# Optimization experiments

Measured on AMD Instinct MI355X. Metric: run time of the kernel, lower is better.

The kernel has to match this reference:

```python
"""Hybrid bidirectional encoder trunk: interleaved chunked gMLP spatial-gating mixer and banded
windowed grouped-query attention with per-head sink logits and a shared T5 relative-position bias.
Each layer is followed by a gated MLP with a centred depthwise convolution over positions.

Inputs:
  x_prompt (BATCH, SEQ, D_MODEL), x_sample (DEC_BATCH, DEC_SEQ, D_MODEL), plus weights.
Outputs:
  (y_prompt (BATCH, SEQ, D_MODEL), y_sample (DEC_BATCH, DEC_SEQ, D_MODEL)), both produced by the
  same DEPTH layers with the same parameter arrays.
"""
import jax, jax.numpy as jnp
from jax import lax
import numpy as np

D_MODEL = 2048
BATCH = 2
SEQ = 8192
DEPTH = 4
DEC_BATCH = 2
DEC_SEQ = 4096

N_MIXERS = 2
N_A_LAYERS = (DEPTH + 1) // 2
N_B_LAYERS = DEPTH // 2
CHUNK = 128
A_WIDTH = D_MODEL
A_GROUPS = 8
A_GROUP_DIM = A_WIDTH // A_GROUPS
HEAD_DIM = 128
N_HEADS = D_MODEL // HEAD_DIM
N_KV_HEADS = 4
Q_PER_KV = N_HEADS // N_KV_HEADS
WINDOW = 128
BLOCK = 128
N_BUCKETS = 32
MAX_DISTANCE = 128
D_FF = ((8 * D_MODEL // 3) + 255) // 256 * 256
CONV_WIDTH = 3
EPS = 1e-6


def rmsnorm(x, g):
    xf = x.astype(jnp.float32)
    y = xf * lax.rsqrt(jnp.mean(xf * xf, axis=-1, keepdims=True) + EPS)
    return (y * g.astype(jnp.float32)).astype(x.dtype)


def _relative_bucket(rel):
    """T5 bidirectional bucket of (key_pos - query_pos); static integer array."""
    half = N_BUCKETS // 2
    max_exact = half // 2
    ret = (rel > 0).astype(np.int32) * half
    n = np.abs(rel)
    nf = np.maximum(n, 1).astype(np.float32)
    large = max_exact + (np.log(nf / max_exact) / np.log(MAX_DISTANCE / max_exact)
                         * (half - max_exact)).astype(np.int32)
    large = np.minimum(large, half - 1)
    return (ret + np.where(n < max_exact, n, large)).astype(np.int32)


def _band_bucket_mask(n_blocks, seq_len):
    """bucket (BLOCK, 3*BLOCK) and validity mask (n_blocks, BLOCK, 3*BLOCK) for banded blocks."""
    a = np.arange(BLOCK)[:, None]
    c = np.arange(3 * BLOCK)[None, :]
    rel = c - BLOCK - a
    bucket = _relative_bucket(rel)
    in_window = np.abs(rel) <= WINDOW
    key_pos = np.arange(n_blocks)[:, None, None] * BLOCK + (c - BLOCK)[None]
    mask = (key_pos >= 0) & (key_pos < seq_len) & in_window[None]
    return bucket, mask


def mixer_a(h, w_in, b_in, v_norm, w_s, b_s, w_out):
    """Chunked gMLP spatial gating: u * (W_s v + b) per channel group within 128-token chunks."""
    B, S, _ = h.shape
    nc = S // CHUNK
    z = jax.nn.gelu(h @ w_in + b_in)
    u, v = jnp.split(z, 2, axis=-1)
    v = rmsnorm(v, v_norm).reshape(B, nc, CHUNK, A_GROUPS, A_GROUP_DIM)
    s = jnp.einsum('gpq,bnqgc->bnpgc', w_s, v) + b_s.T[None, None, :, :, None]
    y = u * s.reshape(B, S, A_WIDTH)
    return y @ w_out


def mixer_b(h, rel_bias, w_qkv, sink, w_out):
    """Windowed GQA (|i-j| <= WINDOW) in banded 128-blocks, T5 relative bias, per-head sink."""
    B, S, _ = h.shape
    nb = S // BLOCK
    qkv = h @ w_qkv
    q, k, v = jnp.split(qkv, [N_HEADS * HEAD_DIM, (N_HEADS + N_KV_HEADS) * HEAD_DIM], axis=-1)
    q = q.reshape(B, nb, BLOCK, N_KV_HEADS, Q_PER_KV, HEAD_DIM)

    def windows(t):
        t = t.reshape(B, S, N_KV_HEADS, HEAD_DIM)
        tp = jnp.pad(t, ((0, 0), (BLOCK, BLOCK), (0, 0), (0, 0)))
        tp = tp.reshape(B, nb + 2, BLOCK, N_KV_HEADS, HEAD_DIM)
        return jnp.concatenate([tp[:, :-2], tp[:, 1:-1], tp[:, 2:]], axis=2)

    kw, vw = windows(k), windows(v)
    bucket, mask = _band_bucket_mask(nb, S)
    bias = rel_bias.astype(jnp.float32)[bucket]
    bias = bias.transpose(2, 0, 1).reshape(N_KV_HEADS, Q_PER_KV, BLOCK, 3 * BLOCK)
    logits = jnp.einsum('bnqkgd,bnckd->bnkgqc', q, kw,
                        preferred_element_type=jnp.float32) * (HEAD_DIM ** -0.5) + bias
    logits = jnp.where(mask[None, :, None, None], logits, -jnp.inf)
    sink_l = sink.astype(jnp.float32).reshape(N_KV_HEADS, Q_PER_KV, 1, 1)
    m = jnp.maximum(jnp.max(logits, axis=-1, keepdims=True), sink_l)
    p = jnp.exp(logits - m)
    denom = jnp.sum(p, axis=-1, keepdims=True) + jnp.exp(sink_l - m)
    p = (p / denom).astype(vw.dtype)
    o = jnp.einsum('bnkgqc,bnckd->bnqkgd', p, vw).reshape(B, S, N_HEADS * HEAD_DIM)
    return o @ w_out


def conv_ffn(h, w_in, conv_w, conv_b, w_out):
    """Gated MLP with centred depthwise conv (width 3) between up-projection and activation."""
    z = h @ w_in
    zp = jnp.pad(z, ((0, 0), (1, 1), (0, 0)))
    z = zp[:, :-2] * conv_w[0] + zp[:, 1:-1] * conv_w[1] + zp[:, 2:] * conv_w[2] + conv_b
    g, u = jnp.split(z, 2, axis=-1)
    return (jax.nn.silu(g) * u) @ w_out


def trunk(x, rel_bias, mix_norm, ffn_norm, final_norm,
          a_w_in, a_b_in, a_v_norm, a_w_s, a_b_s, a_w_out,
          b_w_qkv, b_sink, b_w_out,
          f_w_in, f_conv_w, f_conv_b, f_w_out):
    for i in range(DEPTH):
        h = rmsnorm(x, mix_norm[i])
        j = i // N_MIXERS
        if i % N_MIXERS == 0:
            x = x + mixer_a(h, a_w_in[j], a_b_in[j], a_v_norm[j], a_w_s[j], a_b_s[j], a_w_out[j])
        else:
            x = x + mixer_b(h, rel_bias, b_w_qkv[j], b_sink[j], b_w_out[j])
        h = rmsnorm(x, ffn_norm[i])
        x = x + conv_ffn(h, f_w_in[i], f_conv_w[i], f_conv_b[i], f_w_out[i])
    return rmsnorm(x, final_norm)


def setup_inputs(seed: int = 0) -> dict:
    key = jax.random.key(seed)
    ks = jax.random.split(key, 20)
    f32 = jnp.float32

    def nrm(k, shape, scale):
        return jax.random.normal(k, shape, f32) * scale

    qkv_dim = (N_HEADS + 2 * N_KV_HEADS) * HEAD_DIM
    return {
        "x_prompt": nrm(ks[0], (BATCH, SEQ, D_MODEL), 1.0),
        "x_sample": nrm(ks[1], (DEC_BATCH, DEC_SEQ, D_MODEL), 1.0),
        "rel_bias": nrm(ks[2], (N_BUCKETS, N_HEADS), 0.5),
        "mix_norm": 1.0 + nrm(ks[3], (DEPTH, D_MODEL), 0.02),
        "ffn_norm": 1.0 + nrm(ks[4], (DEPTH, D_MODEL), 0.02),
        "final_norm": 1.0 + nrm(ks[5], (D_MODEL,), 0.02),
        "a_w_in": nrm(ks[6], (N_A_LAYERS, D_MODEL, 2 * A_WIDTH), D_MODEL ** -0.5),
        "a_b_in": nrm(ks[7], (N_A_LAYERS, 2 * A_WIDTH), 0.02),
        "a_v_norm": 1.0 + nrm(ks[8], (N_A_LAYERS, A_WIDTH), 0.02),
        "a_w_s": nrm(ks[9], (N_A_LAYERS, A_GROUPS, CHUNK, CHUNK), CHUNK ** -0.5),
        "a_b_s": 1.0 + nrm(ks[10], (N_A_LAYERS, A_GROUPS, CHUNK), 0.02),
        "a_w_out": nrm(ks[11], (N_A_LAYERS, A_WIDTH, D_MODEL), A_WIDTH ** -0.5),
        "b_w_qkv": nrm(ks[12], (N_B_LAYERS, D_MODEL, qkv_dim), D_MODEL ** -0.5),
        "b_sink": nrm(ks[13], (N_B_LAYERS, N_HEADS), 0.5),
        "b_w_out": nrm(ks[14], (N_B_LAYERS, N_HEADS * HEAD_DIM, D_MODEL), (N_HEADS * HEAD_DIM) ** -0.5),
        "f_w_in": nrm(ks[15], (DEPTH, D_MODEL, 2 * D_FF), D_MODEL ** -0.5),
        "f_conv_w": nrm(ks[16], (DEPTH, CONV_WIDTH, 2 * D_FF), CONV_WIDTH ** -0.5),
        "f_conv_b": nrm(ks[17], (DEPTH, 2 * D_FF), 0.02),
        "f_w_out": nrm(ks[18], (DEPTH, D_FF, D_MODEL), D_FF ** -0.5),
    }


def reference(x_prompt, x_sample, rel_bias, mix_norm, ffn_norm, final_norm,
              a_w_in, a_b_in, a_v_norm, a_w_s, a_b_s, a_w_out,
              b_w_qkv, b_sink, b_w_out,
              f_w_in, f_conv_w, f_conv_b, f_w_out):
    y_prompt = trunk(x_prompt, rel_bias, mix_norm, ffn_norm, final_norm,
                     a_w_in, a_b_in, a_v_norm, a_w_s, a_b_s, a_w_out,
                     b_w_qkv, b_sink, b_w_out,
                     f_w_in, f_conv_w, f_conv_b, f_w_out)
    y_sample = trunk(x_sample, rel_bias, mix_norm, ffn_norm, final_norm,
                     a_w_in, a_b_in, a_v_norm, a_w_s, a_b_s, a_w_out,
                     b_w_qkv, b_sink, b_w_out,
                     f_w_in, f_conv_w, f_conv_b, f_w_out)
    return (y_prompt, y_sample)
```

## Files before the change

### kernel.hip

```cpp
#include <hip/hip_runtime.h>
#include <hip/hip_cooperative_groups.h>
#include <cstdio>
#include <cstdint>
namespace cg = cooperative_groups;
#ifndef MK_COOP
#define MK_COOP 1
#endif
namespace pg8 {
#define PG8_LAS __attribute__((address_space(3)))
typedef unsigned short bf16_t;
typedef short bf16x8 __attribute__((ext_vector_type(8)));
typedef float f32x4 __attribute__((ext_vector_type(4)));
typedef unsigned u32x4 __attribute__((ext_vector_type(4)));
constexpr int BM = 256, BK = 64, HALF = 128, HTB = HALF * BK * 2  , STAGE_BYTES = 8 * HTB, NXCD = 8, WGM = 4;

__host__ __device__ __forceinline__ int lds_byte(int r, int c) { const int st = (r >> 4) * 2 + (c >> 5), rr = r & 15, cc = c & 31, ob = rr * 64 + cc * 2; return st * 1024 + (ob ^ (((ob >> 9) & 1) << 5)); }
__host__ __device__ __forceinline__ void stage_rc(int b, int& R, int& C) { const int st = b / 1024, sb = b % 1024, swz = sb ^ (((sb >> 9) & 1) << 5); R = (st >> 1) * 16 + swz / 64; C = (st & 1) * 32 + (swz % 64) / 2; }
__host__ __device__ __forceinline__ int perm32(int rho) { const int n = rho >> 4, i = rho & 15; return 8 * (i >> 2) + 4 * n + (i & 3); }

struct Unit { int pm, pn; };
struct Gemm { const bf16_t* A; const bf16_t* Bt; int M, N, K; };

struct StaticOrder {
    int nM, nN, nwg, G, c;
    __host__ __device__ void init(int M, int N, int G_, int c_) { nM = M / BM; nN = N / BM; nwg = nM * nN; G = G_; c = c_; }
    __host__ __device__ bool next(int i, Unit& u) const {
        const long L = (long)i * G + c; if (L >= nwg) return false;
        int wgid = (int)L; { const int q = nwg / NXCD, r = nwg % NXCD, xcd = wgid % NXCD, off = wgid / NXCD; wgid = (xcd < r ? xcd * (q + 1) : r * (q + 1) + (xcd - r) * q) + off; }
        const int nig = WGM * nN, gid = wgid / nig, fm = gid * WGM, gsz = (nM - fm) < WGM ? (nM - fm) : WGM;
        u.pm = fm + ((wgid % nig) % gsz); u.pn = (wgid % nig) / gsz; return true;
    }
    __device__ __forceinline__ void a_ready(const Unit&) const {}
    __device__ __forceinline__ void done(const Unit&) const {}
};

__device__ __forceinline__ unsigned cvt_pk_bf16(float lo, float hi) { unsigned r; asm volatile("v_cvt_pk_bf16_f32 %0, %1, %2" : "=v"(r) : "v"(lo), "v"(hi)); return r; }

constexpr int MROWS = 24576;
constexpr float NORM_EPS = 1e-6f;
typedef unsigned long long stat_t;
constexpr float STAT_SCALE = 16777216.0f, STAT_INV = 1.0f / 16777216.0f;
__device__ __forceinline__ stat_t stat_fix(float ss) { return (stat_t)(ss * STAT_SCALE + 0.5f); }
__device__ __forceinline__ float rstd2048(const stat_t* rs, int row) { return rsqrtf((float)rs[row] * (STAT_INV / 2048.0f) + NORM_EPS); }
__device__ __forceinline__ float gelu_tanh(float x) {
    const float t = x * (1.5957691216057308f + 0.07135481627f * x * x);
    const float e = __builtin_amdgcn_exp2f(-1.4426950408889634f * t);
    return x * __builtin_amdgcn_rcpf(1.0f + e);
}
__device__ __forceinline__ bf16_t f2bf_rne(float f) { return (bf16_t)(cvt_pk_bf16(f, 0.f) & 0xffffu); }

struct EpiGeluUV {
    static constexpr bool PERM = true, AFTER_DRAIN = false, APERM = true;
    const stat_t* rs; const float* bias; bf16_t* U; bf16_t* VT; stat_t* rsv;
    __device__ __forceinline__ void operator()(const f32x4 (&acc)[2][2][4][2], const Unit& u, int wr, int wc, int fr_, int fq_) const {
        int fr = fr_, fq = fq_; asm volatile("" : "+v"(fr), "+v"(fq));
        typedef unsigned u32x2v __attribute__((ext_vector_type(2)));
        const int rowb = u.pm * BM + wr * 64 + 4 * fr, colt = u.pn * BM, cl = wc * 32 + 8 * fq;
        f32x4 bv[2][2];
#pragma unroll
        for (int bj = 0; bj < 2; ++bj)
#pragma unroll
            for (int n = 0; n < 2; ++n) bv[bj][n] = *(const f32x4*)(bias + colt + bj * HALF + cl + 4 * n);
        const bool isV = u.pn >= 8;
        float rr[2][4];
#pragma unroll
        for (int ai = 0; ai < 2; ++ai)
#pragma unroll
            for (int m = 0; m < 4; ++m) rr[ai][m] = rstd2048(rs, rowb + ai * HALF + m);
#pragma unroll
        for (int ai = 0; ai < 2; ++ai) {
            float ss[4] = {0.f, 0.f, 0.f, 0.f};
#pragma unroll
            for (int bj = 0; bj < 2; ++bj) {
                float v[4][8];
#pragma unroll
                for (int m = 0; m < 4; ++m)
#pragma unroll
                    for (int n = 0; n < 2; ++n)
#pragma unroll
                        for (int j = 0; j < 4; ++j) v[m][4 * n + j] = gelu_tanh(acc[ai][bj][m][n][j] * rr[ai][m] + bv[bj][n][j]);
                if (!isV) {
#pragma unroll
                    for (int m = 0; m < 4; ++m) {
                        u32x4 w; w.x = cvt_pk_bf16(v[m][0], v[m][1]); w.y = cvt_pk_bf16(v[m][2], v[m][3]); w.z = cvt_pk_bf16(v[m][4], v[m][5]); w.w = cvt_pk_bf16(v[m][6], v[m][7]);
                        *(u32x4*)(U + (size_t)(rowb + ai * HALF + m) * 2048 + colt + bj * HALF + cl) = w; }
                } else {
                    const int c0 = colt - 2048 + bj * HALF + cl, row = rowb + ai * HALF;
                    bf16_t* vp = VT + ((size_t)(row >> 7) * 2048 + c0) * 128 + (row & 127);
#pragma unroll
                    for (int j = 0; j < 8; ++j) {
                        u32x2v w; w.x = cvt_pk_bf16(v[0][j], v[1][j]); w.y = cvt_pk_bf16(v[2][j], v[3][j]);
                        *(u32x2v*)(vp + (size_t)j * 128) = w;
#pragma unroll
                        for (int m = 0; m < 4; ++m) ss[m] += v[m][j] * v[m][j];
                    }
                }
            }
            if (isV) {
#pragma unroll
                for (int m = 0; m < 4; ++m) { float s = ss[m]; s += __shfl_xor(s, 16); s += __shfl_xor(s, 32); if (fq == 0) atomicAdd(rsv + rowb + ai * HALF + m, stat_fix(s)); }
            }
        }
    }
};
struct EpiResid {
    static constexpr bool PERM = true, AFTER_DRAIN = false, APERM = false;
    bf16_t* XB; stat_t* rs_next;
    __device__ __forceinline__ void operator()(const f32x4 (&acc)[2][2][4][2], const Unit& u, int wr, int wc, int fr, int fq) const {
        const int row0 = u.pm * BM + wr * 64 + fr, col0 = u.pn * BM + wc * 32 + 8 * fq;
        u32x4 xv[2][4][2];
#pragma unroll
        for (int ai = 0; ai < 2; ++ai)
#pragma unroll
            for (int m = 0; m < 4; ++m)
#pragma unroll
                for (int bj = 0; bj < 2; ++bj) xv[ai][m][bj] = *(const u32x4*)(XB + (size_t)(row0 + ai * HALF + m * 16) * 2048 + col0 + bj * HALF);
#pragma unroll
        for (int ai = 0; ai < 2; ++ai)
#pragma unroll
            for (int m = 0; m < 4; ++m) {
                const int row = row0 + ai * HALF + m * 16; bf16_t* p = XB + (size_t)row * 2048 + col0; float ss = 0.f;
#pragma unroll
                for (int bj = 0; bj < 2; ++bj) {
                    u32x4 w;
#pragma unroll
                    for (int k = 0; k < 4; ++k) {
                        const float lo = __uint_as_float(xv[ai][m][bj][k] << 16) + acc[ai][bj][m][k >> 1][(k & 1) * 2], hi = __uint_as_float(xv[ai][m][bj][k] & 0xffff0000u) + acc[ai][bj][m][k >> 1][(k & 1) * 2 + 1];
                        const unsigned pk = cvt_pk_bf16(lo, hi); w[k] = pk;
                        const float rl = __uint_as_float(pk << 16), rh = __uint_as_float(pk & 0xffff0000u);
                        ss += rl * rl + rh * rh;
                    }
                    *(u32x4*)(p + bj * HALF) = w;
                }
                ss += __shfl_xor(ss, 16); ss += __shfl_xor(ss, 32); if (fq == 0) atomicAdd(rs_next + row, stat_fix(ss));
            }
    }
};
struct EpiQKV {
    static constexpr bool PERM = true, AFTER_DRAIN = false, APERM = true;
    const stat_t* rs; bf16_t* Q; bf16_t* Kb; bf16_t* VT; float qscale;
    __device__ __forceinline__ void operator()(const f32x4 (&acc)[2][2][4][2], const Unit& u, int wr, int wc, int fr_, int fq_) const {
        int fr = fr_, fq = fq_; asm volatile("" : "+v"(fr), "+v"(fq));
        typedef unsigned u32x2v __attribute__((ext_vector_type(2)));
        const int rowb = u.pm * BM + wr * 64 + 4 * fr, colt = u.pn * BM, cl = wc * 32 + 8 * fq;
        const bool isq = u.pn < 8;
        const unsigned long long ob = (unsigned long long)(isq ? Q : Kb);
        bf16_t* obase = (bf16_t*)(((unsigned long long)(unsigned)__builtin_amdgcn_readfirstlane((int)(ob >> 32)) << 32) | (unsigned)__builtin_amdgcn_readfirstlane((int)ob));
        const int oldc = isq ? 2048 : 512, ocol = isq ? colt : colt - 2048;
        float rr[2][4];
#pragma unroll
        for (int ai = 0; ai < 2; ++ai)
#pragma unroll
            for (int m = 0; m < 4; ++m) { rr[ai][m] = rstd2048(rs, rowb + ai * HALF + m); if (isq) rr[ai][m] *= qscale; }
#pragma unroll
        for (int ai = 0; ai < 2; ++ai)
#pragma unroll
            for (int bj = 0; bj < 2; ++bj) {
                if (u.pn < 10) {
#pragma unroll
                    for (int m = 0; m < 4; ++m) {
                        const f32x4 v0 = acc[ai][bj][m][0] * rr[ai][m], v1 = acc[ai][bj][m][1] * rr[ai][m]; const int row = rowb + ai * HALF + m;
                        u32x4 w; w.x = cvt_pk_bf16(v0[0], v0[1]); w.y = cvt_pk_bf16(v0[2], v0[3]); w.z = cvt_pk_bf16(v1[0], v1[1]); w.w = cvt_pk_bf16(v1[2], v1[3]);
                        *(u32x4*)(obase + (size_t)row * oldc + ocol + bj * HALF + cl) = w; }
                } else {
                    bf16_t* vp = VT + (size_t)(colt - 2560 + bj * HALF + cl) * MROWS + rowb + ai * HALF;
#pragma unroll
                    for (int n = 0; n < 2; ++n)
#pragma unroll
                        for (int j = 0; j < 4; ++j) {
                            u32x2v w; w.x = cvt_pk_bf16(acc[ai][bj][0][n][j] * rr[ai][0], acc[ai][bj][1][n][j] * rr[ai][1]); w.y = cvt_pk_bf16(acc[ai][bj][2][n][j] * rr[ai][2], acc[ai][bj][3][n][j] * rr[ai][3]);
                            *(u32x2v*)(vp + (size_t)(4 * n + j) * MROWS) = w; }
                }
            }
    }
};
__device__ __forceinline__ float dpp_shr1(float old, float v) { return __builtin_bit_cast(float, __builtin_amdgcn_update_dpp(__builtin_bit_cast(int, old), __builtin_bit_cast(int, v), 0x111, 0xf, 0xf, false)); }
__device__ __forceinline__ float dpp_shl1(float old, float v) { return __builtin_bit_cast(float, __builtin_amdgcn_update_dpp(__builtin_bit_cast(int, old), __builtin_bit_cast(int, v), 0x101, 0xf, 0xf, false)); }
__device__ __forceinline__ float fma_s(float a, float b, float c) { float d; asm("v_fma_f32 %0, %1, %2, %3" : "=v"(d) : "v"(a), "v"(b), "v"(c)); return d; }
__device__ __forceinline__ float silu_f(float g) { return g * __builtin_amdgcn_rcpf(1.0f + __builtin_amdgcn_exp2f(-1.4426950408889634f * g)); }
struct EpiConvGate {
    static constexpr bool PERM = true, AFTER_DRAIN = false, APERM = true;
    static constexpr int DFF_ = 5632, NZ_ = 11264;
    const stat_t* rs; const float* cw; const float* cb; bf16_t* ACT; float* HZ; PG8_LAS unsigned char* xch;
    __device__ __forceinline__ void operator()(const f32x4 (&acc)[2][2][4][2], const Unit& u, int wr, int wc, int fr_, int fq_) const {
        typedef unsigned u32x2v __attribute__((ext_vector_type(2)));
        int fr = fr_, fq = fq_; asm volatile("" : "+v"(fr), "+v"(fq));
        f32x4 z[2][2][4][2];
        const int rowb = u.pm * BM + wr * 64 + 4 * fr;
#pragma unroll
        for (int ai = 0; ai < 2; ++ai)
#pragma unroll
            for (int m = 0; m < 4; ++m) { const float r = rstd2048(rs, rowb + ai * HALF + m);
#pragma unroll
                for (int bj = 0; bj < 2; ++bj)
#pragma unroll
                    for (int n = 0; n < 2; ++n) z[ai][bj][m][n] = acc[ai][bj][m][n] * r; }
        PG8_LAS f32x4* X4 = (PG8_LAS f32x4*)xch;
#define XIDX(wr_, ai_, fl_) ((((((wr_) * 4 + wc) * 2 + (ai_)) * 2 + (fl_)) * 4 + fq) * 4)
#pragma unroll
        for (int ai = 0; ai < 2; ++ai) {
            if (fr == 0) {
#pragma unroll
                for (int bj = 0; bj < 2; ++bj)
#pragma unroll
                    for (int n = 0; n < 2; ++n) X4[XIDX(wr, ai, 0) + bj * 2 + n] = z[ai][bj][0][n]; }
            if (fr == 15) {
#pragma unroll
                for (int bj = 0; bj < 2; ++bj)
#pragma unroll
                    for (int n = 0; n < 2; ++n) X4[XIDX(wr, ai, 1) + bj * 2 + n] = z[ai][bj][3][n]; }
        }
        {   const int hcol = u.pn * BM + wc * 32 + 8 * fq;
            if (wr == 0 && fr == 0) {
#pragma unroll
                for (int m = 0; m < 2; ++m)
#pragma unroll
                    for (int bj = 0; bj < 2; ++bj)
#pragma unroll
                        for (int n = 0; n < 2; ++n) *(f32x4*)(HZ + (size_t)(u.pm * 4 + m) * NZ_ + hcol + bj * HALF + 4 * n) = z[0][bj][m][n]; }
            if (wr == 1 && fr == 15) {
#pragma unroll
                for (int m = 2; m < 4; ++m)
#pragma unroll
                    for (int bj = 0; bj < 2; ++bj)
#pragma unroll
                        for (int n = 0; n < 2; ++n) *(f32x4*)(HZ + (size_t)(u.pm * 4 + m) * NZ_ + hcol + bj * HALF + 4 * n) = z[1][bj][m][n]; }
        }
        asm volatile("s_waitcnt lgkmcnt(0)" ::: "memory"); __builtin_amdgcn_s_barrier(); asm volatile("" ::: "memory");
        const int ch0 = u.pn * HALF + wc * 32 + 8 * fq;
// ... 19 lines not shown
                    const f32x2 g0 = PAIR(z[ai][0][0][n]), g1 = PAIR(z[ai][0][1][n]), g2 = PAIR(z[ai][0][2][n]), g3 = PAIR(z[ai][0][3][n]);
                    const f32x2 u0 = PAIR(z[ai][1][0][n]), u1 = PAIR(z[ai][1][1][n]), u2 = PAIR(z[ai][1][2][n]), u3 = PAIR(z[ai][1][3][n]);
                    const f32x2 pBg2 = PAIR(pBg), nBg2 = PAIR(nBg), pBu2 = PAIR(pBu), nBu2 = PAIR(nBu);
                    f32x2 pg, ng, pu, nu;
                    pg.x = dpp_shr1(pBg2.x, g3.x); pg.y = dpp_shr1(pBg2.y, g3.y); ng.x = dpp_shl1(nBg2.x, g0.x); ng.y = dpp_shl1(nBg2.y, g0.y);
                    pu.x = dpp_shr1(pBu2.x, u3.x); pu.y = dpp_shr1(pBu2.y, u3.y); nu.x = dpp_shl1(nBu2.x, u0.x); nu.y = dpp_shl1(nBu2.y, u0.y);
                    const f32x2 A0 = PAIR(w0g), A1 = PAIR(w1g), A2 = PAIR(w2g), AB = PAIR(bg), C0 = PAIR(w0u), C1 = PAIR(w1u), C2 = PAIR(w2u), CB = PAIR(bu);
                    f32x2 G[4], U[4];
                    G[0] = A0 * pg + (A1 * g0 + (A2 * g1 + AB)); G[1] = A0 * g0 + (A1 * g1 + (A2 * g2 + AB)); G[2] = A0 * g1 + (A1 * g2 + (A2 * g3 + AB)); G[3] = A0 * g2 + (A1 * g3 + (A2 * ng + AB));
                    U[0] = C0 * pu + (C1 * u0 + (C2 * u1 + CB)); U[1] = C0 * u0 + (C1 * u1 + (C2 * u2 + CB)); U[2] = C0 * u1 + (C1 * u2 + (C2 * u3 + CB)); U[3] = C0 * u2 + (C1 * u3 + (C2 * nu + CB));
#pragma unroll
                    for (int m = 0; m < 4; ++m) {
                        const f32x2 t = G[m] * (-1.4426950408889634f);
                        f32x2 e; e.x = __builtin_amdgcn_exp2f(t.x); e.y = __builtin_amdgcn_exp2f(t.y);
                        const f32x2 d = e + 1.0f;
                        f32x2 r; r.x = __builtin_amdgcn_rcpf(d.x); r.y = __builtin_amdgcn_rcpf(d.y);
                        const f32x2 q = (G[m] * U[m]) * r;
                        o[m][2 * h] = q.x; o[m][2 * h + 1] = q.y;
                    }
#undef PAIR
                }
#pragma unroll
                for (int m = 0; m < 4; ++m) { ow[m][2 * n] = cvt_pk_bf16(o[m][0], o[m][1]); ow[m][2 * n + 1] = cvt_pk_bf16(o[m][2], o[m][3]); }
            }
#pragma unroll
            for (int m = 0; m < 4; ++m) { u32x4 w; w.x = ow[m][0]; w.y = ow[m][1]; w.z = ow[m][2]; w.w = ow[m][3];
                *(u32x4*)(ACT + (size_t)(rowb + ai * HALF + m) * DFF_ + ch0) = w; }
            asm volatile("" ::: "memory");
        }
#undef XIDX
    }
};

template <class Epi, class Sched, bool ALIGN_EPI = false, bool SP2 = false>
__device__ __forceinline__ void gemm_phase(PG8_LAS unsigned char* lds, const Gemm g, const Sched& S, const Epi& E) {
    int tid_ = threadIdx.x; asm volatile("" : "+v"(tid_)); const int tid = tid_, wid = __builtin_amdgcn_readfirstlane(tid >> 6), lane = tid & 63, wr = wid >> 2, wc = wid & 3, fr = lane & 15, fq = lane >> 4;
    const int K = g.K, nt = K / BK;
    unsigned voffA[2], voffB[2];
#pragma unroll
    for (int i = 0; i < 2; ++i) { int R, C; stage_rc(tid * 16 + i * 8192, R, C); const int Rb = Epi::PERM ? ((R & ~31) + perm32(R & 31)) : R;
        const int Ra = Epi::APERM ? ((R & ~63) + ((R & 15) << 2) + ((R >> 4) & 3)) : R;
        voffA[i] = (unsigned)(Ra * K + C) * 2u; voffB[i] = (unsigned)(Rb * K + C) * 2u; }
    const size_t kstep = (size_t)(BK * 2);
    const size_t hstep = (size_t)HALF * K * 2;
    const size_t tstep = 2 * hstep;
    const unsigned ldsw = (unsigned)wid * 1024u;
    const int aoff = lds_byte(wr * 64 + fr, fq * 8), boff = lds_byte(wc * 32 + fr, fq * 8);
#define PG8_SA(b, h) (((b) * 2 + (h)) * HTB)
#define PG8_SB(b, h) ((4 + (b) * 2 + (h)) * HTB)
#define PG8_STAGE(bufoff, gbase, voff) do { _Pragma("unroll") for (int _i = 0; _i < 2; ++_i) \
        __builtin_amdgcn_global_load_lds((const unsigned*)((const char*)(gbase) + (voff)[_i]), (PG8_LAS unsigned*)(lds + (bufoff) + ldsw + _i * 8192), 16, 0, 0); } while (0)
#define PG8_LDA(dst, b, h) do { _Pragma("unroll") for (int m = 0; m < 4; ++m) _Pragma("unroll") for (int k = 0; k < 2; ++k) dst[m][k] = *(const PG8_LAS bf16x8*)(lds + PG8_SA(b, h) + aoff + m * 2048 + k * 1024); } while (0)
#define PG8_LDB(dst, b, h) do { _Pragma("unroll") for (int n = 0; n < 2; ++n) _Pragma("unroll") for (int k = 0; k < 2; ++k) dst[n][k] = *(const PG8_LAS bf16x8*)(lds + PG8_SB(b, h) + boff + n * 2048 + k * 1024); } while (0)
#define PG8_MMA(ai, bj, At, Bt) do { __builtin_amdgcn_s_setprio(1); _Pragma("unroll") for (int m = 0; m < 4; ++m) _Pragma("unroll") for (int n = 0; n < 2; ++n) _Pragma("unroll") for (int k = 0; k < 2; ++k) \
        acc[ai][bj][m][n] = __builtin_amdgcn_mfma_f32_16x16x32_bf16(Bt[n][k], At[m][k], acc[ai][bj][m][n], 0, 0, 0); __builtin_amdgcn_s_setprio(0); } while (0)
#define PG8_WAIT_V(n) asm volatile("s_waitcnt vmcnt(" #n ")" ::: "memory")
#define PG8_WAIT_L(n) asm volatile("s_waitcnt lgkmcnt(" #n ")" ::: "memory")
#define PG8_BAR __builtin_amdgcn_s_barrier()
#define PG8_SCHED __builtin_amdgcn_sched_barrier(0)
    Unit cur, nxt; int ui = 0;
    if (!S.next(0, cur)) return;
    f32x4 acc[2][2][4][2];
#pragma unroll
    for (int a = 0; a < 2; ++a)
#pragma unroll
        for (int b = 0; b < 2; ++b)
#pragma unroll
            for (int m = 0; m < 4; ++m)
#pragma unroll
                for (int n = 0; n < 2; ++n) acc[a][b][m][n] = (f32x4){0.f, 0.f, 0.f, 0.f};
    bf16x8 At[4][2], B0[2][2], B1[2][2];
    const char* cA = (const char*)g.A + (size_t)cur.pm * tstep; const char* cB = (const char*)g.Bt + (size_t)cur.pn * tstep;
    S.a_ready(cur);
    if constexpr (SP2) {
        PG8_STAGE(PG8_SB(0, 0), cB, voffB); PG8_STAGE(PG8_SB(0, 1), cB + hstep, voffB); PG8_STAGE(PG8_SA(0, 0), cA, voffA); PG8_STAGE(PG8_SA(0, 1), cA + hstep, voffA);
        if (wr == 1) PG8_BAR;
        PG8_WAIT_V(2); PG8_BAR;
        PG8_STAGE(PG8_SB(1, 0), cB + kstep, voffB); PG8_STAGE(PG8_SA(1, 0), cA + kstep, voffA); PG8_STAGE(PG8_SB(1, 1), cB + hstep + kstep, voffB);
        PG8_WAIT_V(6); PG8_BAR;
    } else {
        PG8_STAGE(PG8_SB(0, 0), cB, voffB); PG8_STAGE(PG8_SA(0, 0), cA, voffA); PG8_STAGE(PG8_SB(0, 1), cB + hstep, voffB); PG8_STAGE(PG8_SA(0, 1), cA + hstep, voffA);
        if (wr == 1) PG8_BAR;
        PG8_WAIT_V(4); PG8_BAR;
        PG8_STAGE(PG8_SB(1, 0), cB + kstep, voffB); PG8_STAGE(PG8_SA(1, 0), cA + kstep, voffA); PG8_STAGE(PG8_SB(1, 1), cB + hstep + kstep, voffB);
        PG8_WAIT_V(6); PG8_BAR;
    }
    for (;;) {
        const bool has_next = S.next(ui + 1, nxt);
// ... 48 lines not shown
    }
    PG8_WAIT_V(0);
    if constexpr (!ALIGN_EPI) { if (wr == 0) PG8_BAR; }
    PG8_BAR;
    if constexpr (Epi::AFTER_DRAIN) { E.fused(acc, cur, wr, wc, fr, fq, lds, wid, lane); S.done(cur); }
#undef PG8_SA
#undef PG8_SB
#undef PG8_STAGE
#undef PG8_LDA
#undef PG8_LDB
#undef PG8_MMA
#undef PG8_WAIT_V
#undef PG8_WAIT_L
#undef PG8_BAR
#undef PG8_SCHED
}
}

constexpr int NW = 8;
constexpr int M = 24576, DM = 2048, DFF = 5632, NZ = 2 * DFF, NQKV = 3072, AW = 2048;
constexpr int SEQ_P = 8192, SEQ_S = 4096, ROWS_P = 2 * SEQ_P;
constexpr float EPS = 1e-6f, LOG2E = 1.4426950408889634f;
constexpr size_t MiB = 1u << 20;
constexpr size_t WS_RS = 0;
constexpr size_t WS_BAR = 3 * MiB;
constexpr size_t WS_W = 4 * MiB;
constexpr size_t SZ_AIN = (size_t)4096 * 2048 * 2, SZ_SQ = (size_t)2048 * 2048 * 2, SZ_QKV = (size_t)3072 * 2048 * 2, SZ_FIN = (size_t)NZ * 2048 * 2, SZ_FOUT = (size_t)2048 * DFF * 2;
constexpr size_t WS_AIN = WS_W, WS_AOUT = WS_AIN + 2 * SZ_AIN, WS_BQKV = WS_AOUT + 2 * SZ_SQ, WS_BOUT = WS_BQKV + 2 * SZ_QKV, WS_FIN = WS_BOUT + 2 * SZ_SQ, WS_FOUT = WS_FIN + 4 * SZ_FIN;
constexpr size_t WS_XB = WS_FOUT + 4 * SZ_FOUT;
constexpr size_t SZ_ROWS = (size_t)M * 2048 * 2;
constexpr size_t WS_ACT = WS_XB + SZ_ROWS;
constexpr size_t WS_HZ = WS_ACT + (size_t)M * DFF * 2;
constexpr size_t WS_R = WS_HZ + (size_t)96 * 4 * NZ * 4;
constexpr size_t WS_END = WS_R + 3 * SZ_ROWS;
constexpr size_t R_U = 0, R_VT2 = SZ_ROWS, R_Y = 2 * SZ_ROWS;
constexpr size_t R_Q = 0, R_K = SZ_ROWS, R_VTA = R_K + (size_t)M * 512 * 2, R_O = R_VTA + (size_t)M * 512 * 2;
constexpr int XCH_OFF = 131072, BARST_OFF = 131072 + 8192, LDS_BYTES = 131072 + 8192 + 16;

#define LAS __attribute__((address_space(3)))
typedef unsigned short bf16;
typedef float f32x4 __attribute__((ext_vector_type(4)));
typedef short bf16x8 __attribute__((ext_vector_type(8)));
typedef unsigned u32x4v __attribute__((ext_vector_type(4)));
typedef unsigned u32x2v __attribute__((ext_vector_type(2)));
using pg8::cvt_pk_bf16; using pg8::stat_t; using pg8::stat_fix; using pg8::STAT_INV;
__device__ __forceinline__ float bf_lo(unsigned w) { return __uint_as_float(w << 16); }
__device__ __forceinline__ float bf_hi(unsigned w) { return __uint_as_float(w & 0xffff0000u); }
__device__ __forceinline__ float wave_sum(float v) {
#pragma unroll
    for (int o = 1; o < 64; o <<= 1) v += __shfl_xor(v, o);
    return v;
}

struct Args { const float* in[19]; float* out; unsigned char* ws; int ph_lo, ph_hi, coop, pad; };

__device__ __forceinline__ void transpose_item(const float* W, int K, int N, bf16* WT, const float* gain, LAS float* scr, int item, int lane, bool ffn_perm) {
    const int nblk = N / 64, kb = item / nblk, nb = item % nblk, k0 = 64 * kb, n0 = 64 * nb;
    int d0 = n0; if (ffn_perm) { const int half = n0 >= DFF, cc = n0 - half * DFF; d0 = (cc >> 7) * 256 + half * 128 + (cc & 127); }
    const int lr = lane >> 4, lc = (lane & 15) * 4;
    const float* src = W + (size_t)(k0 + lr) * N + n0 + lc;
    f32x4 v[16];
#pragma unroll
    for (int i = 0; i < 16; ++i) v[i] = __builtin_nontemporal_load((const f32x4*)(src + (size_t)(4 * i) * N));
#pragma unroll
    for (int i = 0; i < 16; ++i) { LAS float* d = scr + (4 * i + lr) * 65 + lc; d[0] = v[i][0]; d[1] = v[i][1]; d[2] = v[i][2]; d[3] = v[i][3]; }
    asm volatile("s_waitcnt lgkmcnt(0)" ::: "memory");
    const int c = lane & 7;
// ... 239 lines not shown
                for (int a = 0; a < 8; ++a) { const f32x4 o = Oacc[qf][a] * inv; u32x2v w; w.x = cvt_pk_bf16(o[0], o[1]); w.y = cvt_pk_bf16(o[2], o[3]); *(u32x2v*)(orow + 16 * a) = w; }
            }
            if (nunit < NU) attn_seq((nunit >> 3) * 128, s0, s1);
        }
        ustart = (nunit != unit); unit = nunit; kb = nkb;
    }
}

__device__ __forceinline__ bool seq_start(int t) { return t == 0 || t == SEQ_P || t == ROWS_P || t == ROWS_P + SEQ_S || t >= M; }
__device__ __forceinline__ void ffn_fix_phase(const float* HZ, const float* cw, const float* cb, bf16* ACT, int tid) {
    constexpr int NC4 = DFF / 4;
    const int total = 192 * NC4;
    const f32x4 zero4 = (f32x4){0.f, 0.f, 0.f, 0.f};
    for (int it = blockIdx.x * 512 + tid; it < total; it += gridDim.x * 512) {
        const int ri = it / NC4, c4 = it - ri * NC4, pm = ri >> 1, last = ri & 1, t = pm * 256 + last * 255, ch = 4 * c4;
        const int gi = (ch >> 7) * 256 + (ch & 127), ui = gi + 128;
        const float* hp = last ? HZ + (size_t)(pm * 4 + 2) * NZ : (seq_start(t) ? nullptr : HZ + (size_t)(pm * 4 - 1) * NZ);
        const float* hc = HZ + (size_t)(pm * 4 + (last ? 3 : 0)) * NZ;
        const float* hn = last ? (seq_start(t + 1) ? nullptr : HZ + (size_t)(pm * 4 + 4) * NZ) : HZ + (size_t)(pm * 4 + 1) * NZ;
        const f32x4 pg = hp ? *(const f32x4*)(hp + gi) : zero4, pu = hp ? *(const f32x4*)(hp + ui) : zero4;
        const f32x4 cg_ = *(const f32x4*)(hc + gi), cu = *(const f32x4*)(hc + ui);
        const f32x4 ng = hn ? *(const f32x4*)(hn + gi) : zero4, nu = hn ? *(const f32x4*)(hn + ui) : zero4;
        const f32x4 w0g = *(const f32x4*)(cw + ch), w1g = *(const f32x4*)(cw + NZ + ch), w2g = *(const f32x4*)(cw + 2 * NZ + ch), bg = *(const f32x4*)(cb + ch);
        const f32x4 w0u = *(const f32x4*)(cw + DFF + ch), w1u = *(const f32x4*)(cw + NZ + DFF + ch), w2u = *(const f32x4*)(cw + 2 * NZ + DFF + ch), bu = *(const f32x4*)(cb + DFF + ch);
        float o[4];
#pragma unroll
        for (int j = 0; j < 4; ++j) {
            const float g = w0g[j] * pg[j] + w1g[j] * cg_[j] + w2g[j] * ng[j] + bg[j];
            const float u = w0u[j] * pu[j] + w1u[j] * cu[j] + w2u[j] * nu[j] + bu[j];
            o[j] = pg8::silu_f(g) * u;
        }
        u32x2v w; w.x = cvt_pk_bf16(o[0], o[1]); w.y = cvt_pk_bf16(o[2], o[3]);
        *(u32x2v*)(ACT + (size_t)t * DFF + ch) = w;
    }
}

__device__ __forceinline__ void final_phase(const bf16* XB, float* out, const stat_t* rs, const float* gain, int wave, int lane) {
    const int gw = blockIdx.x * NW + wave, ngw = gridDim.x * NW;
    for (int row = gw; row < M; row += ngw) {
        const float r = rsqrtf((float)rs[row] * (STAT_INV / 2048.f) + EPS);
#pragma unroll
        for (int j = 0; j < 8; ++j) {
            const u32x2v w = *(const u32x2v*)(XB + (size_t)row * DM + j * 256 + lane * 4);
            const f32x4 g = *(const f32x4*)(gain + j * 256 + lane * 4);
            f32x4 v; v[0] = bf_lo(w.x) * r * g[0]; v[1] = bf_hi(w.x) * r * g[1]; v[2] = bf_lo(w.y) * r * g[2]; v[3] = bf_hi(w.y) * r * g[3];
            *(f32x4*)(out + (size_t)row * DM + j * 256 + lane * 4) = v;
        }
    }
}

#define XB_TMO      128
#define XB_XCNT(j)  (256  + 64 * (j))
#define XB_XSUB(j)  (1280 + 64 * (j))
#define XB_XGEN(j)  (2304 + 64 * (j))
#define XB_TOP      3328
#define XB_TOPGEN   3392
#define XCD_BAR_WORDS 3456
#define XB_SPIN_CAP (1u << 18)

__device__ __forceinline__ unsigned xb_ld(unsigned* p)              { return __hip_atomic_load(p, __ATOMIC_RELAXED, __HIP_MEMORY_SCOPE_AGENT); }
__device__ __forceinline__ unsigned xb_add(unsigned* p, unsigned v) { return __hip_atomic_fetch_add(p, v, __ATOMIC_RELAXED, __HIP_MEMORY_SCOPE_AGENT); }
__device__ __forceinline__ unsigned xb_xcc_id() { return (unsigned)__builtin_amdgcn_s_getreg((3 << 11) | 20) & 0xFu; }
#define XB_SPIN(cond, bar) do { unsigned _sp = 0; while (cond) { __builtin_amdgcn_s_sleep(1); \
    if ((++_sp & 255u) == 0u) { if (xb_ld(&(bar)[XB_TMO])) break; if (_sp > XB_SPIN_CAP) { atomicAdd(&(bar)[XB_TMO], 1u); break; } } } } while (0)

struct XcdBarrier {
// ... 19 lines not shown
    }
    nloc = mine > 0u ? mine : 1u; nx = cnt > 0u ? cnt : 1u;
}

__device__ __forceinline__ void xcd_barrier(const XcdBarrier& b) {
    asm volatile("s_waitcnt vmcnt(0)" ::: "memory");
    __syncthreads();
    if (threadIdx.x == 0) {
        unsigned* bar = b.bar;
        __builtin_amdgcn_s_waitcnt(0);
        unsigned nloc = b.st[0], nx = b.st[1];
        if (nloc == 0u) { xcd_barrier_complete(bar, b.x, nloc, nx); b.st[0] = nloc; b.st[1] = nx; }
        const unsigned old = xb_add(&bar[XB_XSUB(b.x)], 1u);
        const unsigned gen = old / nloc;
        if (old + 1u == (gen + 1u) * nloc) {
            __builtin_amdgcn_fence(__ATOMIC_RELEASE, "agent");
            asm volatile("s_waitcnt vmcnt(0)" ::: "memory");
            const unsigned og = xb_add(&bar[XB_TOP], 1u);
            const unsigned tg = og / nx;
            if (og + 1u == (tg + 1u) * nx) xb_add(&bar[XB_TOPGEN], 1u);
            else XB_SPIN(xb_ld(&bar[XB_TOPGEN]) == tg, bar);
            __builtin_amdgcn_fence(__ATOMIC_ACQUIRE, "agent");
            xb_add(&bar[XB_XGEN(b.x)], 1u);
            asm volatile("s_waitcnt vmcnt(0)" ::: "memory");
        } else {
            XB_SPIN(xb_ld(&bar[XB_XGEN(b.x)]) == gen, bar);
            __builtin_amdgcn_fence(__ATOMIC_ACQUIRE, "agent");
            asm volatile("s_waitcnt vmcnt(0)" ::: "memory");
        }
    }
    __syncthreads();
}

constexpr int N_PHASES = 26;
__global__ void __launch_bounds__(NW * 64, 2) fwd_kernel(Args a) {
    extern __shared__ __attribute__((aligned(16))) unsigned char lds_raw[];
    LAS unsigned char* lds = (LAS unsigned char*)lds_raw;
    unsigned char* ws = a.ws;
    stat_t* RS = (stat_t*)(ws + WS_RS); stat_t* RSV = RS + 9 * M;
    bf16* XB = (bf16*)(ws + WS_XB); bf16* ACT = (bf16*)(ws + WS_ACT); unsigned char* R = ws + WS_R;
    const int G = gridDim.x;
    if (threadIdx.x < 4) ((LAS unsigned*)(lds + BARST_OFF))[threadIdx.x] = 0u;
    if (a.ph_lo == 0 && blockIdx.x == 0) { unsigned* bw = (unsigned*)(ws + WS_BAR); for (int i = threadIdx.x; i < XCD_BAR_WORDS; i += NW * 64) bw[i] = 0u; }
    __syncthreads();
    XcdBarrier bar; bar.bar = (unsigned*)(ws + WS_BAR); bar.x = 0; bar.st = (volatile LAS unsigned*)(lds + BARST_OFF);
#pragma unroll 1
    for (int ph = a.ph_lo; ph < a.ph_hi; ++ph) {
        int tid_ = threadIdx.x; asm volatile("" : "+v"(tid_));
        const int tid = tid_, lane = tid & 63, wave = __builtin_amdgcn_readfirstlane(tid >> 6);
        int bx_ = blockIdx.x; asm volatile("" : "+s"(bx_)); const int bx = bx_;
        if (ph == 0) prologue_phase(a, lds, tid, wave, lane);
        else if (ph == N_PHASES - 1) final_phase(XB, a.out, RS + 8 * M, a.in[5], wave, lane);
        else {
            const int li = (ph - 1) / 6, sp = (ph - 1) % 6, j = li >> 1; const bool isA = (li & 1) == 0;
            if (sp == 0 && isA) {
                pg8::Gemm g{XB, (const bf16*)(ws + WS_AIN + j * SZ_AIN), M, 4096, 2048}; pg8::StaticOrder S; S.init(M, 4096, G, bx);
                pg8::EpiGeluUV E{RS + (2 * li) * M, a.in[7] + j * 4096, (bf16*)(R + R_U), (bf16*)(R + R_VT2), RSV + j * M};
                pg8::gemm_phase<pg8::EpiGeluUV, pg8::StaticOrder, true, true>(lds, g, S, E);
            } else if (sp == 0) {
                pg8::Gemm g{XB, (const bf16*)(ws + WS_BQKV + j * SZ_QKV), M, NQKV, 2048}; pg8::StaticOrder S; S.init(M, NQKV, G, bx);
                pg8::EpiQKV E{RS + (2 * li) * M, (bf16*)(R + R_Q), (bf16*)(R + R_K), (bf16*)(R + R_VTA), 0.08838834764831845f * LOG2E};
                pg8::gemm_phase<pg8::EpiQKV, pg8::StaticOrder, true, true>(lds, g, S, E);
            } else if (sp == 1 && isA) {
                a2_phase(lds, a.in[9] + (size_t)j * 8 * 128 * 128, a.in[10] + j * 8 * 128, a.in[8] + j * 2048, RSV + j * M, (const bf16*)(R + R_U), (const bf16*)(R + R_VT2), (bf16*)(R + R_Y), tid, wave, lane);
            } else if (sp == 1) {
                attn_phase(lds, (const bf16*)(R + R_Q), (const bf16*)(R + R_K), (const bf16*)(R + R_VTA), (bf16*)(R + R_O), a.in[2], a.in[13] + j * 16, tid, wave, lane);
            } else if (sp == 2 || sp == 5) {
                const bf16* A; const bf16* Bt; int K; stat_t* rsn;
                if (sp == 2) { A = isA ? (const bf16*)(R + R_Y) : (const bf16*)(R + R_O); Bt = isA ? (const bf16*)(ws + WS_AOUT + j * SZ_SQ) : (const bf16*)(ws + WS_BOUT + j * SZ_SQ); K = 2048; rsn = RS + (2 * li + 1) * M; }
                else { A = ACT; Bt = (const bf16*)(ws + WS_FOUT + li * SZ_FOUT); K = DFF; rsn = RS + (2 * li + 2) * M; }
                pg8::Gemm g{A, Bt, M, 2048, K}; pg8::StaticOrder S; S.init(M, 2048, G, bx);
                pg8::EpiResid E{XB, rsn};
                pg8::gemm_phase<pg8::EpiResid, pg8::StaticOrder, true, true>(lds, g, S, E);
            } else if (sp == 3) {
                pg8::Gemm g{XB, (const bf16*)(ws + WS_FIN + li * SZ_FIN), M, NZ, 2048}; pg8::StaticOrder S; S.init(M, NZ, G, bx);
                pg8::EpiConvGate E{RS + (2 * li + 1) * M, a.in[16] + (size_t)li * 3 * NZ, a.in[17] + (size_t)li * NZ, ACT, (float*)(ws + WS_HZ), lds + XCH_OFF};
                pg8::gemm_phase<pg8::EpiConvGate, pg8::StaticOrder, true, true>(lds, g, S, E);
            } else {
                ffn_fix_phase((const float*)(ws + WS_HZ), a.in[16] + (size_t)li * 3 * NZ, a.in[17] + (size_t)li * NZ, ACT, tid);
            }
        }
        if (a.coop && ph + 1 < a.ph_hi) {
            if (ph == 0) { cg::this_grid().sync(); bar = xcd_barrier_post((unsigned*)(ws + WS_BAR), (volatile LAS unsigned*)(lds + BARST_OFF)); }
            else xcd_barrier(bar);
        }
    }
}

extern "C" void kernel_launch(void* const* d_in, const int* in_sizes, int n_in, void* d_out, int out_size, void* d_ws, size_t ws_size, hipStream_t stream) {
    static int grid = 0;
    if (grid == 0) {
        if (n_in != 19 || out_size != M * DM || ws_size < WS_END) { fprintf(stderr, "kernel_launch: unexpected shapes (n_in %d out %d ws %zu need %zu)\n", n_in, out_size, ws_size, (size_t)WS_END); grid = -1; return; }
        int dev = 0, cus = 0, per_cu = 0;
        hipGetDevice(&dev); hipDeviceGetAttribute(&cus, hipDeviceAttributeMultiprocessorCount, dev);
        hipFuncSetAttribute((const void*)fwd_kernel, hipFuncAttributeMaxDynamicSharedMemorySize, LDS_BYTES);
        if (hipOccupancyMaxActiveBlocksPerMultiprocessor(&per_cu, (const void*)fwd_kernel, NW * 64, LDS_BYTES) != hipSuccess || per_cu < 1) { fprintf(stderr, "kernel_launch: occupancy query says %d\n", per_cu); per_cu = 1; }
        (void)hipGetLastError();
        grid = cus > 0 ? cus : 256;
    }
    if (grid < 0) return;
    Args a{};
    for (int i = 0; i < 19; ++i) a.in[i] = (const float*)d_in[i];
    a.out = (float*)d_out; a.ws = (unsigned char*)d_ws; a.pad = 0;
#if MK_COOP
    a.ph_lo = 0; a.ph_hi = N_PHASES; a.coop = 1;
    void* kargs[] = {&a};
    hipError_t e = hipLaunchCooperativeKernel((const void*)fwd_kernel, dim3(grid), dim3(NW * 64), kargs, LDS_BYTES, stream);
    if (e != hipSuccess) fprintf(stderr, "cooperative launch failed: %s (grid %d)\n", hipGetErrorString(e), grid);
#else
// ... 5 lines not shown
```

Before: 8.946 ms.

## Quantize FFN input projection to int8 and use i8 MFMA

Adds a per-row symmetric int8 quantization pass for the FFN input weights (once) and for the residual stream before each FFN input GEMM. That GEMM then runs on int8 MFMA (16x16x64) with K halved in bf16-element units, and the epilogue dequantizes using the row and column scales. The aim is to double MFMA throughput and halve operand bandwidth on the largest GEMM. In exchange it adds a quantization phase and a grid barrier per layer, and accuracy may suffer from int8 rounding. The shared scale workspace offsets also look ad hoc.

```diff
diff --git a/kernel.hip b/kernel.hip
--- a/kernel.hip
+++ b/kernel.hip
@@ -50,7 +50,7 @@
 __device__ __forceinline__ bf16_t f2bf_rne(float f) { return (bf16_t)(cvt_pk_bf16(f, 0.f) & 0xffffu); }
 
 struct EpiGeluUV {
-    static constexpr bool PERM = true, AFTER_DRAIN = false, APERM = true;
+    static constexpr bool PERM = true, AFTER_DRAIN = false, APERM = true, I8 = false;
     const stat_t* rs; const float* bias; bf16_t* U; bf16_t* VT; stat_t* rsv;
     __device__ __forceinline__ void operator()(const f32x4 (&acc)[2][2][4][2], const Unit& u, int wr, int wc, int fr_, int fq_) const {
         int fr = fr_, fq = fq_; asm volatile("" : "+v"(fr), "+v"(fq));
@@ -104,7 +104,7 @@
     }
 };
 struct EpiResid {
-    static constexpr bool PERM = true, AFTER_DRAIN = false, APERM = false;
+    static constexpr bool PERM = true, AFTER_DRAIN = false, APERM = false, I8 = false;
     bf16_t* XB; stat_t* rs_next;
     __device__ __forceinline__ void operator()(const f32x4 (&acc)[2][2][4][2], const Unit& u, int wr, int wc, int fr, int fq) const {
         const int row0 = u.pm * BM + wr * 64 + fr, col0 = u.pn * BM + wc * 32 + 8 * fq;
@@ -137,7 +137,7 @@
     }
 };
 struct EpiQKV {
-    static constexpr bool PERM = true, AFTER_DRAIN = false, APERM = true;
+    static constexpr bool PERM = true, AFTER_DRAIN = false, APERM = true, I8 = false;
     const stat_t* rs; bf16_t* Q; bf16_t* Kb; bf16_t* VT; float qscale;
     __device__ __forceinline__ void operator()(const f32x4 (&acc)[2][2][4][2], const Unit& u, int wr, int wc, int fr_, int fq_) const {
         int fr = fr_, fq = fq_; asm volatile("" : "+v"(fr), "+v"(fq));
@@ -179,22 +179,28 @@
 __device__ __forceinline__ float fma_s(float a, float b, float c) { float d; asm("v_fma_f32 %0, %1, %2, %3" : "=v"(d) : "v"(a), "v"(b), "v"(c)); return d; }
 __device__ __forceinline__ float silu_f(float g) { return g * __builtin_amdgcn_rcpf(1.0f + __builtin_amdgcn_exp2f(-1.4426950408889634f * g)); }
 struct EpiConvGate {
-    static constexpr bool PERM = true, AFTER_DRAIN = false, APERM = true;
+    static constexpr bool PERM = true, AFTER_DRAIN = false, APERM = true, I8 = true;
     static constexpr int DFF_ = 5632, NZ_ = 11264;
-    const stat_t* rs; const float* cw; const float* cb; bf16_t* ACT; float* HZ; PG8_LAS unsigned char* xch;
+    const stat_t* rs; const float* cw; const float* cb; bf16_t* ACT; float* HZ; PG8_LAS unsigned char* xch; const float* sx; const float* sw;
     __device__ __forceinline__ void operator()(const f32x4 (&acc)[2][2][4][2], const Unit& u, int wr, int wc, int fr_, int fq_) const {
         typedef unsigned u32x2v __attribute__((ext_vector_type(2)));
         int fr = fr_, fq = fq_; asm volatile("" : "+v"(fr), "+v"(fq));
         f32x4 z[2][2][4][2];
         const int rowb = u.pm * BM + wr * 64 + 4 * fr;
+        f32x4 swv[2][2];
+#pragma unroll
+        for (int bj = 0; bj < 2; ++bj)
+#pragma unroll
+            for (int n = 0; n < 2; ++n) swv[bj][n] = *(const f32x4*)(sw + u.pn * BM + bj * HALF + wc * 32 + 8 * fq + 4 * n);
 #pragma unroll
         for (int ai = 0; ai < 2; ++ai)
 #pragma unroll
-            for (int m = 0; m < 4; ++m) { const float r = rstd2048(rs, rowb + ai * HALF + m);
+            for (int m = 0; m < 4; ++m) { const float r = rstd2048(rs, rowb + ai * HALF + m) * sx[rowb + ai * HALF + m];
 #pragma unroll
                 for (int bj = 0; bj < 2; ++bj)
 #pragma unroll
-                    for (int n = 0; n < 2; ++n) z[ai][bj][m][n] = acc[ai][bj][m][n] * r; }
+                    for (int n = 0; n < 2; ++n) { typedef int i32x4 __attribute__((ext_vector_type(4)));
+                        z[ai][bj][m][n] = __builtin_convertvector(__builtin_bit_cast(i32x4, acc[ai][bj][m][n]), f32x4) * (swv[bj][n] * r); } }
         PG8_LAS f32x4* X4 = (PG8_LAS f32x4*)xch;
 #define XIDX(wr_, ai_, fl_) ((((((wr_) * 4 + wc) * 2 + (ai_)) * 2 + (fl_)) * 4 + fq) * 4)
 #pragma unroll
@@ -280,6 +286,11 @@
     }
 };
 
+template <bool I8> __device__ __forceinline__ f32x4 mma16(bf16x8 b, bf16x8 a, f32x4 c) {
+    if constexpr (I8) { typedef int i32x4 __attribute__((ext_vector_type(4)));
+        return __builtin_bit_cast(f32x4, __builtin_amdgcn_mfma_i32_16x16x64_i8(__builtin_bit_cast(i32x4, b), __builtin_bit_cast(i32x4, a), __builtin_bit_cast(i32x4, c), 0, 0, 0)); }
+    else return __builtin_amdgcn_mfma_f32_16x16x32_bf16(b, a, c, 0, 0, 0);
+}
 template <class Epi, class Sched, bool ALIGN_EPI = false, bool SP2 = false>
 __device__ __forceinline__ void gemm_phase(PG8_LAS unsigned char* lds, const Gemm g, const Sched& S, const Epi& E) {
     int tid_ = threadIdx.x; asm volatile("" : "+v"(tid_)); const int tid = tid_, wid = __builtin_amdgcn_readfirstlane(tid >> 6), lane = tid & 63, wr = wid >> 2, wc = wid & 3, fr = lane & 15, fq = lane >> 4;
@@ -301,7 +312,7 @@
 #define PG8_LDA(dst, b, h) do { _Pragma("unroll") for (int m = 0; m < 4; ++m) _Pragma("unroll") for (int k = 0; k < 2; ++k) dst[m][k] = *(const PG8_LAS bf16x8*)(lds + PG8_SA(b, h) + aoff + m * 2048 + k * 1024); } while (0)
 #define PG8_LDB(dst, b, h) do { _Pragma("unroll") for (int n = 0; n < 2; ++n) _Pragma("unroll") for (int k = 0; k < 2; ++k) dst[n][k] = *(const PG8_LAS bf16x8*)(lds + PG8_SB(b, h) + boff + n * 2048 + k * 1024); } while (0)
 #define PG8_MMA(ai, bj, At, Bt) do { __builtin_amdgcn_s_setprio(1); _Pragma("unroll") for (int m = 0; m < 4; ++m) _Pragma("unroll") for (int n = 0; n < 2; ++n) _Pragma("unroll") for (int k = 0; k < 2; ++k) \
-        acc[ai][bj][m][n] = __builtin_amdgcn_mfma_f32_16x16x32_bf16(Bt[n][k], At[m][k], acc[ai][bj][m][n], 0, 0, 0); __builtin_amdgcn_s_setprio(0); } while (0)
+        acc[ai][bj][m][n] = mma16<Epi::I8>(Bt[n][k], At[m][k], acc[ai][bj][m][n]); __builtin_amdgcn_s_setprio(0); } while (0)
 #define PG8_WAIT_V(n) asm volatile("s_waitcnt vmcnt(" #n ")" ::: "memory")
 #define PG8_WAIT_L(n) asm volatile("s_waitcnt lgkmcnt(" #n ")" ::: "memory")
 #define PG8_BAR __builtin_amdgcn_s_barrier()
@@ -416,7 +427,10 @@
 constexpr size_t WS_ACT = WS_XB + SZ_ROWS;
 constexpr size_t WS_HZ = WS_ACT + (size_t)M * DFF * 2;
 constexpr size_t WS_R = WS_HZ + (size_t)96 * 4 * NZ * 4;
-constexpr size_t WS_END = WS_R + 3 * SZ_ROWS;
+constexpr size_t WS_XQ = WS_R + 3 * SZ_ROWS;
+constexpr size_t WS_FINQ = WS_XQ + (size_t)M * 2048;
+constexpr size_t WS_END = WS_FINQ + (size_t)4 * NZ * 2048;
+constexpr size_t WS_SX = 3 * MiB + 131072, WS_SW = 3 * MiB + 262144;
 constexpr size_t R_U = 0, R_VT2 = SZ_ROWS, R_Y = 2 * SZ_ROWS;
 constexpr size_t R_Q = 0, R_K = SZ_ROWS, R_VTA = R_K + (size_t)M * 512 * 2, R_O = R_VTA + (size_t)M * 512 * 2;
 constexpr int XCH_OFF = 131072, BARST_OFF = 131072 + 8192, LDS_BYTES = 131072 + 8192 + 16;
@@ -722,6 +736,33 @@
         }
         u32x2v w; w.x = cvt_pk_bf16(o[0], o[1]); w.y = cvt_pk_bf16(o[2], o[3]);
         *(u32x2v*)(ACT + (size_t)t * DFF + ch) = w;
+    }
+}
+
+__device__ __forceinline__ void quant_rows_phase(const bf16* src, unsigned char* dst, float* scale, int R, int wave, int lane) {
+    const int gw = blockIdx.x * NW + wave, ngw = gridDim.x * NW;
+    for (int row = gw; row < R; row += ngw) {
+        const u32x4v* p = (const u32x4v*)(src + (size_t)row * 2048 + lane * 32);
+        u32x4v v[4];
+#pragma unroll
+        for (int i = 0; i < 4; ++i) v[i] = p[i];
+        float f[32]; float mx = 0.f;
+#pragma unroll
+        for (int i = 0; i < 4; ++i)
+#pragma unroll
+            for (int k = 0; k < 4; ++k) { f[8 * i + 2 * k] = bf_lo(v[i][k]); f[8 * i + 2 * k + 1] = bf_hi(v[i][k]); mx = fmaxf(mx, fmaxf(fabsf(f[8 * i + 2 * k]), fabsf(f[8 * i + 2 * k + 1]))); }
+#pragma unroll
+        for (int o = 1; o < 64; o <<= 1) mx = fmaxf(mx, __shfl_xor(mx, o));
+        const float inv = mx > 0.f ? 127.0f / mx : 0.f;
+        if (lane == 0) scale[row] = mx * (1.0f / 127.0f);
+        u32x4v o[2];
+#pragma unroll
+        for (int d = 0; d < 8; ++d) {
+            const int q0 = (int)__builtin_rintf(f[4 * d] * inv), q1 = (int)__builtin_rintf(f[4 * d + 1] * inv), q2 = (int)__builtin_rintf(f[4 * d + 2] * inv), q3 = (int)__builtin_rintf(f[4 * d + 3] * inv);
+            o[d >> 2][d & 3] = (unsigned)(q0 & 255) | ((unsigned)(q1 & 255) << 8) | ((unsigned)(q2 & 255) << 16) | ((unsigned)q3 << 24);
+        }
+        u32x4v* q = (u32x4v*)(dst + (size_t)row * 2048 + lane * 32);
+        q[0] = o[0]; q[1] = o[1];
     }
 }
 
@@ -807,7 +848,7 @@
     __syncthreads();
 }
 
-constexpr int N_PHASES = 26;
+constexpr int N_PHASES = 31;
 __global__ void __launch_bounds__(NW * 64, 2) fwd_kernel(Args a) {
     extern __shared__ __attribute__((aligned(16))) unsigned char lds_raw[];
     LAS unsigned char* lds = (LAS unsigned char*)lds_raw;
@@ -825,9 +866,12 @@
         const int tid = tid_, lane = tid & 63, wave = __builtin_amdgcn_readfirstlane(tid >> 6);
         int bx_ = blockIdx.x; asm volatile("" : "+s"(bx_)); const int bx = bx_;
         if (ph == 0) prologue_phase(a, lds, tid, wave, lane);
+        else if (ph == 1) quant_rows_phase((const bf16*)(ws + WS_FIN), ws + WS_FINQ, (float*)(ws + WS_SW), 4 * NZ, wave, lane);
         else if (ph == N_PHASES - 1) final_phase(XB, a.out, RS + 8 * M, a.in[5], wave, lane);
         else {
-            const int li = (ph - 1) / 6, sp = (ph - 1) % 6, j = li >> 1; const bool isA = (li & 1) == 0;
+            const int li = (ph - 2) / 7, sp7 = (ph - 2) % 7, j = li >> 1; const bool isA = (li & 1) == 0;
+            const int sp = sp7 < 3 ? sp7 : sp7 - 1;
+            if (sp7 == 3) quant_rows_phase(XB, ws + WS_XQ, (float*)(ws + WS_SX), M, wave, lane); else
             if (sp == 0 && isA) {
                 pg8::Gemm g{XB, (const bf16*)(ws + WS_AIN + j * SZ_AIN), M, 4096, 2048}; pg8::StaticOrder S; S.init(M, 4096, G, bx);
                 pg8::EpiGeluUV E{RS + (2 * li) * M, a.in[7] + j * 4096, (bf16*)(R + R_U), (bf16*)(R + R_VT2), RSV + j * M};
@@ -848,8 +892,8 @@
                 pg8::EpiResid E{XB, rsn};
                 pg8::gemm_phase<pg8::EpiResid, pg8::StaticOrder, true, true>(lds, g, S, E);
             } else if (sp == 3) {
-                pg8::Gemm g{XB, (const bf16*)(ws + WS_FIN + li * SZ_FIN), M, NZ, 2048}; pg8::StaticOrder S; S.init(M, NZ, G, bx);
-                pg8::EpiConvGate E{RS + (2 * li + 1) * M, a.in[16] + (size_t)li * 3 * NZ, a.in[17] + (size_t)li * NZ, ACT, (float*)(ws + WS_HZ), lds + XCH_OFF};
+                pg8::Gemm g{(const bf16*)(ws + WS_XQ), (const bf16*)(ws + WS_FINQ + (size_t)li * NZ * 2048), M, NZ, 1024}; pg8::StaticOrder S; S.init(M, NZ, G, bx);
+                pg8::EpiConvGate E{RS + (2 * li + 1) * M, a.in[16] + (size_t)li * 3 * NZ, a.in[17] + (size_t)li * NZ, ACT, (float*)(ws + WS_HZ), lds + XCH_OFF, (const float*)(ws + WS_SX), (const float*)(ws + WS_SW) + (size_t)li * NZ};
                 pg8::gemm_phase<pg8::EpiConvGate, pg8::StaticOrder, true, true>(lds, g, S, E);
             } else {
                 ffn_fix_phase((const float*)(ws + WS_HZ), a.in[16] + (size_t)li * 3 * NZ, a.in[17] + (size_t)li * NZ, ACT, tid);
```

New measurement: 7.499 ms. -16.2%, faster.
